# Kernel tuning notes

Measured on AMD Instinct MI355X. Metric: run time of the kernel, lower is better.

## Reference

```python
"""Hybrid bidirectional encoder block (parallel head groups, Hymba-style).

Per layer:
  x += 1/2 * SwiGLU_1(RMSNorm(x))                       (macaron half-step FFN)
  h  = RMSNorm(x); [A | B] = split(h @ w_in)             (one combined input projection)
     A: GQA, per-head q/k RMSNorm, 2-D axial rotary over the token grid, dense bidirectional,
        swept in 128-query blocks
     B: LongNet-style dilated sliding-window attention, 3 head groups with (window, dilation)
        (128,1), (512,4), (2048,16), centred windows, strided key gather, T5 relative bias,
        the groups combined per head slot by their softmax denominators
  x += concat(A, B) @ w_out                              (one output projection)
  x += CrossAttn(RMSNorm(x), RMSNorm(mem))               (4 heads into 256 memory tokens)
  x += 1/2 * SwiGLU_2(RMSNorm(x))
final RMSNorm.

Inputs:  x (BATCH, SEQ, D_MODEL) f32, mem (BATCH, 256, D_MODEL) f32, weights.
Output:  (BATCH, SEQ, D_MODEL).
"""
import jax, jax.numpy as jnp
from jax import lax
import numpy as np

D_MODEL = 2048
BATCH = 2
SEQ = 16384
DEPTH = 1

HEAD_DIM = 128
A_Q_HEADS = 8
A_KV_HEADS = 2
B_HEADS = 8
DIL_WINDOWS = (128, 512, 2048)
DIL_RATES = (1, 4, 16)
N_DIL = 3
MEM_TOKENS = 256
MEM_HEADS = 4
D_FF = 5632
NUM_BUCKETS = 32
MAX_DISTANCE = 1024
GRID_W = 64
ROPE_THETA = 10000.0
QBLOCK = 128
EPS = 1e-6
NEG = -1e30

A_Q_W = A_Q_HEADS * HEAD_DIM
A_KV_W = A_KV_HEADS * HEAD_DIM
B_W = B_HEADS * HEAD_DIM
IN_W = A_Q_W + 2 * A_KV_W + 3 * N_DIL * B_W
MIX_W = A_Q_W + B_W
MEM_W = MEM_HEADS * HEAD_DIM


def rms_norm(x, g):
    xf = x.astype(jnp.float32)
    y = xf * lax.rsqrt(jnp.mean(xf * xf, axis=-1, keepdims=True) + EPS)
    return (y * g.astype(jnp.float32)).astype(x.dtype)


def swiglu(h, w_gate, w_up, w_down):
    return (jax.nn.silu(h @ w_gate) * (h @ w_up)) @ w_down


def axial_rope_tables(seq_len):
    """cos/sin of shape (S, 2, HEAD_DIM//4): axis 0 = row, axis 1 = column."""
    rows = seq_len // GRID_W
    row = jnp.repeat(jnp.arange(rows), GRID_W).astype(jnp.float32)
    col = jnp.tile(jnp.arange(GRID_W), rows).astype(jnp.float32)
    nf = HEAD_DIM // 4
    inv_freq = ROPE_THETA ** (-jnp.arange(nf, dtype=jnp.float32) / nf)
    ang = jnp.stack([row[:, None] * inv_freq, col[:, None] * inv_freq], axis=1)
    return jnp.cos(ang), jnp.sin(ang)


def apply_axial_rope(x, cos, sin):
    """x (B,S,H,dh): first half of dh rotated by row angle, second half by column angle."""
    nf = HEAD_DIM // 4
    xs = x.astype(jnp.float32).reshape(*x.shape[:-1], 2, 2, nf)
    x1, x2 = xs[..., 0, :], xs[..., 1, :]
    c, s = cos[None, :, None], sin[None, :, None]
    out = jnp.stack([x1 * c - x2 * s, x2 * c + x1 * s], axis=-2)
    return out.reshape(x.shape).astype(x.dtype)


def t5_buckets(rel):
    """Bidirectional T5 bucket of relative position rel = key - query (static numpy ints)."""
    nb = NUM_BUCKETS // 2
    max_exact = nb // 2
    ret = (rel > 0).astype(np.int32) * nb
    n = np.abs(rel)
    large = max_exact + (np.log(np.maximum(n, 1) / max_exact)
                         / np.log(MAX_DISTANCE / max_exact) * (nb - max_exact)).astype(np.int32)
    large = np.minimum(large, nb - 1)
    return (ret + np.where(n < max_exact, n, large)).astype(np.int32)


def gqa_axial_attention(q, k, v, cos, sin, g_q, g_k):
    """q (B,S,Hq,dh), k/v (B,S,Hkv,dh); dense bidirectional, 128-query blocks."""
    bsz, seq_len = q.shape[:2]
    q = apply_axial_rope(rms_norm(q, g_q), cos, sin)
    k = apply_axial_rope(rms_norm(k, g_k), cos, sin)
    grp = A_Q_HEADS // A_KV_HEADS
    nblk = seq_len // QBLOCK
    qb = jnp.moveaxis(q.reshape(bsz, nblk, QBLOCK, A_KV_HEADS, grp, HEAD_DIM), 1, 0)
    scale = HEAD_DIM ** -0.5

    def block(qblk):
        s = jnp.einsum('bqkgd,bskd->bkgqs', qblk, k).astype(jnp.float32) * scale
        p = jax.nn.softmax(s, axis=-1).astype(v.dtype)
        return jnp.einsum('bkgqs,bskd->bqkgd', p, v)

    o = lax.map(block, qb)
    return jnp.moveaxis(o, 0, 1).reshape(bsz, seq_len, A_Q_W)


def dilated_group_attention(q, k, v, bias, dilation, side):
    """Centred dilated window: query t attends t + dilation*j, j in [-side, side].
    q/k/v (B,S,H,dh); bias (H, 2*side+1) f32. Returns o (B,S,H,dh) f32, lse (B,S,H) f32."""
    bsz, seq_len, nh, dh = q.shape
    offsets = dilation * jnp.arange(-side, side + 1)
    nblk = seq_len // QBLOCK
    qb = jnp.moveaxis(q.reshape(bsz, nblk, QBLOCK, nh, dh), 1, 0)
    starts = jnp.arange(nblk) * QBLOCK
    scale = dh ** -0.5

    def block(args):
        qblk, start = args
        idx = start + jnp.arange(QBLOCK)[:, None] + offsets[None, :]
        valid = (idx >= 0) & (idx < seq_len)
        idx = jnp.clip(idx, 0, seq_len - 1)
        kg = k[:, idx]
        vg = v[:, idx]
        s = jnp.einsum('bqhd,bqwhd->bhqw', qblk, kg).astype(jnp.float32) * scale
        s = jnp.where(valid[None, None], s + bias[None, :, None, :], NEG)
        m = jnp.max(s, axis=-1, keepdims=True)
        p = jnp.exp(s - m)
        l = jnp.sum(p, axis=-1)
        o = jnp.einsum('bhqw,bqwhd->bqhd', p.astype(vg.dtype), vg).astype(jnp.float32)
        o = o / jnp.transpose(l, (0, 2, 1))[..., None]
        lse = jnp.transpose(m[..., 0] + jnp.log(l), (0, 2, 1))
        return o, lse

    o, lse = lax.map(block, (qb, starts))
    o = jnp.moveaxis(o, 0, 1).reshape(bsz, seq_len, nh, dh)
    lse = jnp.moveaxis(lse, 0, 1).reshape(bsz, seq_len, nh)
    return o, lse


def dilated_mixture(q, k, v, rel_bias):
    """q/k/v (B,S,N_DIL,H,dh); groups combined per head slot by softmax denominators."""
    bsz, seq_len = q.shape[:2]
    outs, lses = [], []
    for g in range(N_DIL):
        side = DIL_WINDOWS[g] // (2 * DIL_RATES[g])
        rel = DIL_RATES[g] * np.arange(-side, side + 1)
        buckets = jnp.asarray(t5_buckets(rel))
        bias = rel_bias[:, g * B_HEADS:(g + 1) * B_HEADS].astype(jnp.float32)[buckets].T
        o, lse = dilated_group_attention(q[:, :, g], k[:, :, g], v[:, :, g], bias,
                                         DIL_RATES[g], side)
        outs.append(o)
        lses.append(lse)
    w = jax.nn.softmax(jnp.stack(lses, 0), axis=0)
    o = jnp.sum(w[..., None] * jnp.stack(outs, 0), axis=0)
    return o.reshape(bsz, seq_len, B_W).astype(q.dtype)


def memory_cross_attention(h, hm, w_q, w_kv, w_o):
    bsz, seq_len = h.shape[:2]
    q = (h @ w_q).reshape(bsz, seq_len, MEM_HEADS, HEAD_DIM)
    kv = hm @ w_kv
    k = kv[..., :MEM_W].reshape(bsz, -1, MEM_HEADS, HEAD_DIM)
    v = kv[..., MEM_W:].reshape(bsz, -1, MEM_HEADS, HEAD_DIM)
    s = jnp.einsum('bshd,bmhd->bhsm', q, k).astype(jnp.float32) * HEAD_DIM ** -0.5
    p = jax.nn.softmax(s, axis=-1).astype(v.dtype)
    o = jnp.einsum('bhsm,bmhd->bshd', p, v).reshape(bsz, seq_len, MEM_W)
    return o @ w_o


def setup_inputs(seed: int = 0) -> dict:
    key = jax.random.key(seed)
    ks = jax.random.split(key, 24)
    f32 = jnp.float32

    def dense(k, shape, fan_in):
        return jax.random.normal(k, shape, f32) * (fan_in ** -0.5)

    def gain(k, shape):
        return 1.0 + 0.05 * jax.random.normal(k, shape, f32)

    L = DEPTH
    return {
        "x": jax.random.normal(ks[0], (BATCH, SEQ, D_MODEL), f32),
        "mem": jax.random.normal(ks[1], (BATCH, MEM_TOKENS, D_MODEL), f32),
        "ffn1_norm": gain(ks[2], (L, D_MODEL)),
        "ffn1_w_gate": dense(ks[3], (L, D_MODEL, D_FF), D_MODEL),
        "ffn1_w_up": dense(ks[4], (L, D_MODEL, D_FF), D_MODEL),
        "ffn1_w_down": dense(ks[5], (L, D_FF, D_MODEL), D_FF),
        "mix_norm": gain(ks[6], (L, D_MODEL)),
        "w_in": dense(ks[7], (L, D_MODEL, IN_W), D_MODEL),
        "q_norm_a": gain(ks[8], (L, HEAD_DIM)),
        "k_norm_a": gain(ks[9], (L, HEAD_DIM)),
        "rel_bias": 0.1 * jax.random.normal(ks[10], (NUM_BUCKETS, N_DIL * B_HEADS), f32),
        "w_out": dense(ks[11], (L, MIX_W, D_MODEL), MIX_W),
        "mem_x_norm": gain(ks[12], (L, D_MODEL)),
        "mem_m_norm": gain(ks[13], (L, D_MODEL)),
        "w_q_mem": dense(ks[14], (L, D_MODEL, MEM_W), D_MODEL),
        "w_kv_mem": dense(ks[15], (L, D_MODEL, 2 * MEM_W), D_MODEL),
        "w_o_mem": dense(ks[16], (L, MEM_W, D_MODEL), MEM_W),
        "ffn2_norm": gain(ks[17], (L, D_MODEL)),
        "ffn2_w_gate": dense(ks[18], (L, D_MODEL, D_FF), D_MODEL),
        "ffn2_w_up": dense(ks[19], (L, D_MODEL, D_FF), D_MODEL),
        "ffn2_w_down": dense(ks[20], (L, D_FF, D_MODEL), D_FF),
        "final_norm": gain(ks[21], (D_MODEL,)),
    }


def reference(x, mem, ffn1_norm, ffn1_w_gate, ffn1_w_up, ffn1_w_down, mix_norm, w_in,
              q_norm_a, k_norm_a, rel_bias, w_out, mem_x_norm, mem_m_norm, w_q_mem,
              w_kv_mem, w_o_mem, ffn2_norm, ffn2_w_gate, ffn2_w_up, ffn2_w_down, final_norm):
    bsz, seq_len, _ = x.shape
    cos, sin = axial_rope_tables(seq_len)
    o_aq = A_Q_W
    o_ak = o_aq + A_KV_W
    o_av = o_ak + A_KV_W
    o_bq = o_av + N_DIL * B_W
    o_bk = o_bq + N_DIL * B_W
    for l in range(DEPTH):
        x = x + 0.5 * swiglu(rms_norm(x, ffn1_norm[l]), ffn1_w_gate[l], ffn1_w_up[l], ffn1_w_down[l])

        h = rms_norm(x, mix_norm[l])
        proj = h @ w_in[l]
        qa = proj[..., :o_aq].reshape(bsz, seq_len, A_Q_HEADS, HEAD_DIM)
        ka = proj[..., o_aq:o_ak].reshape(bsz, seq_len, A_KV_HEADS, HEAD_DIM)
        va = proj[..., o_ak:o_av].reshape(bsz, seq_len, A_KV_HEADS, HEAD_DIM)
        qb = proj[..., o_av:o_bq].reshape(bsz, seq_len, N_DIL, B_HEADS, HEAD_DIM)
        kb = proj[..., o_bq:o_bk].reshape(bsz, seq_len, N_DIL, B_HEADS, HEAD_DIM)
        vb = proj[..., o_bk:].reshape(bsz, seq_len, N_DIL, B_HEADS, HEAD_DIM)
        out_a = gqa_axial_attention(qa, ka, va, cos, sin, q_norm_a[l], k_norm_a[l])
        out_b = dilated_mixture(qb, kb, vb, rel_bias)
        x = x + jnp.concatenate([out_a, out_b], axis=-1) @ w_out[l]

        x = x + memory_cross_attention(rms_norm(x, mem_x_norm[l]), rms_norm(mem, mem_m_norm[l]),
                                       w_q_mem[l], w_kv_mem[l], w_o_mem[l])

        x = x + 0.5 * swiglu(rms_norm(x, ffn2_norm[l]), ffn2_w_gate[l], ffn2_w_up[l], ffn2_w_down[l])
    return rms_norm(x, final_norm)
```

## Files before the change

kernel.hip:

```cpp
#include <hip/hip_runtime.h>
#include <hip/hip_bf16.h>
#include <hip/hip_cooperative_groups.h>
#include <cstdio>
#include <cstdint>
#include <cmath>
namespace cg = cooperative_groups;

#ifndef ATT_SD0
#define ATT_SD0 2
#endif
#ifndef MK_N_LAUNCHES
#define MK_N_LAUNCHES 1
#endif

namespace pg8 {
#define PG8_LAS __attribute__((address_space(3)))
typedef unsigned short bf16_t;
typedef short bf16x8 __attribute__((ext_vector_type(8)));
typedef float f32x4 __attribute__((ext_vector_type(4)));
typedef unsigned u32x4 __attribute__((ext_vector_type(4)));
constexpr int BM = 256, BK = 64, HALF = 128, HTB = HALF * BK * 2, STAGE_BYTES = 8 * HTB, NXCD = 8, WGM = 8;

__host__ __device__ __forceinline__ int lds_byte(int r, int c) { const int st = (r >> 4) * 2 + (c >> 5), rr = r & 15, cc = c & 31, ob = rr * 64 + cc * 2; return st * 1024 + (ob ^ (((ob >> 9) & 1) << 5)); }
__host__ __device__ __forceinline__ void stage_rc(int b, int& R, int& C) { const int st = b / 1024, sb = b % 1024, swz = sb ^ (((sb >> 9) & 1) << 5); R = (st >> 1) * 16 + swz / 64; C = (st & 1) * 32 + (swz % 64) / 2; }
// ... 263 lines not shown
        if constexpr (ALIGN_EPI) { if (wr == 1) PG8_BAR; }
    }
    PG8_WAIT_V(0);
    if constexpr (!ALIGN_EPI) { if (wr == 0) PG8_BAR; }
    PG8_BAR;
#undef PG8_SA
#undef PG8_SB
#undef PG8_STAGE
#undef PG8_LDA
#undef PG8_LDB
#undef PG8_MMA
#undef PG8_WAIT_V
#undef PG8_WAIT_L
#undef PG8_BAR
#undef PG8_SCHED
}
}

namespace att {
using bf16 = __hip_bfloat16;
constexpr int D = 128, NW = 8, QBLK = 32, KVBLK = 64;
constexpr float SCALE = 0.088388347648318440f;
constexpr float THR = 8.f;
constexpr size_t SHM_V = KVBLK * D * 2, SHM_K = KVBLK * D * 2, SHM_ATTN = 2 * SHM_V + 2 * SHM_K + NW * 64 * 4;
constexpr int TAB_N = 640, TAB_PAD = 320;
using bf16x8 = __attribute__((ext_vector_type(8))) short;
using s16x4  = __attribute__((ext_vector_type(4))) short;
using f32x16 = __attribute__((ext_vector_type(16))) float;
using u32x4  = __attribute__((ext_vector_type(4))) unsigned;
#define KSWZ(row, colB) ((row) * 256 + ((colB) ^ (((row) & 7) << 4)))
#define SBAR() __builtin_amdgcn_sched_barrier(0)
__device__ __forceinline__ int crow(int r, int hi) { return (r & 3) + 8 * (r >> 2) + 4 * hi; }
__device__ __forceinline__ unsigned cvtpk(float lo, float hi) { unsigned r; asm volatile("v_cvt_pk_bf16_f32 %0, %1, %2" : "=v"(r) : "v"(lo), "v"(hi)); return r; }

__device__ __forceinline__ void partialSM(f32x16& p0, f32x16& p1, float& m_reg, float& mn, float& alpha) {
  constexpr float C = SCALE * 1.4426950408889634f;
  float pmax = p0[0];
#pragma unroll
  for (int r = 1; r < 16; ++r) pmax = fmaxf(pmax, p0[r]);
#pragma unroll
  for (int r = 0; r < 16; ++r) pmax = fmaxf(pmax, p1[r]);
  { auto rr = __builtin_amdgcn_permlane32_swap(__float_as_uint(pmax), __float_as_uint(pmax), false, false);
    pmax = fmaxf(__uint_as_float(rr[0]), __uint_as_float(rr[1])); }
  if (__builtin_expect(__all(pmax - m_reg <= THR / SCALE), 1)) { mn = m_reg; alpha = 1.f; }
  else { mn = fmaxf(m_reg, pmax); alpha = __builtin_amdgcn_exp2f((m_reg - mn) * C); m_reg = mn; }
  float mnC = -mn * C;
#pragma unroll
  for (int r = 0; r < 16; ++r) p0[r] = fmaf(p0[r], C, mnC);
#pragma unroll
  for (int r = 0; r < 16; ++r) p1[r] = fmaf(p1[r], C, mnC);
#pragma unroll
  for (int r = 0; r < 16; ++r) p0[r] = __builtin_amdgcn_exp2f(p0[r]);
}
__device__ __forceinline__ void finishSM(f32x16& p0, f32x16& p1, float alpha, float& l_reg, bf16x8& pa0, bf16x8& pa1, bf16x8& pa2, bf16x8& pa3) {
#pragma unroll
  for (int r = 0; r < 16; ++r) p1[r] = __builtin_amdgcn_exp2f(p1[r]);
  float ps = 0;
#pragma unroll
  for (int r = 0; r < 16; ++r) ps += p0[r];
#pragma unroll
  for (int r = 0; r < 16; ++r) ps += p1[r];
  { auto rr = __builtin_amdgcn_permlane32_swap(__float_as_uint(ps), __float_as_uint(ps), false, false);
    ps = __uint_as_float(rr[0]) + __uint_as_float(rr[1]); }
  l_reg = l_reg * alpha + ps;
#define PK4(P, BASE, OUT) do { unsigned a0 = cvtpk(P[BASE + 0], P[BASE + 1]), a1 = cvtpk(P[BASE + 2], P[BASE + 3]);   \
    unsigned b0 = cvtpk(P[BASE + 4], P[BASE + 5]), b1 = cvtpk(P[BASE + 6], P[BASE + 7]);                              \
    auto r0 = __builtin_amdgcn_permlane32_swap(a0, b0, false, false); auto r1 = __builtin_amdgcn_permlane32_swap(a1, b1, false, false); \
    u32x4 w = {r0[0], r1[0], r0[1], r1[1]}; OUT = *reinterpret_cast<bf16x8*>(&w); } while (0)
  PK4(p0, 0, pa0); PK4(p0, 8, pa1); PK4(p1, 0, pa2); PK4(p1, 8, pa3);
#undef PK4
}
__device__ __forceinline__ void qkt(f32x16& p0, f32x16& p1, const bf16* Ks, const bf16x8* qr, int r32, int hi) {
  p0 = f32x16{}; p1 = f32x16{};
#pragma unroll
  for (int d0 = 0; d0 < 8; ++d0) { int cb = (d0 * 16 + hi * 8) * 2;
    bf16x8 b0 = *reinterpret_cast<const bf16x8*>((const char*)Ks + KSWZ(r32, cb));
    bf16x8 b1 = *reinterpret_cast<const bf16x8*>((const char*)Ks + KSWZ(32 + r32, cb));
    p0 = __builtin_amdgcn_mfma_f32_32x32x16_bf16(b0, qr[d0], p0, 0, 0, 0);
    p1 = __builtin_amdgcn_mfma_f32_32x32x16_bf16(b1, qr[d0], p1, 0, 0, 0); }
}
__device__ __forceinline__ int v_st(int k, int c) { const int kk = (k & ~0xC) | ((k & 4) << 1) | ((k & 8) >> 1); return ((kk >> 3) * 4 + (c >> 5)) * 512 + ((kk & 7) * 32 + (c & 31)) * 2; }
__device__ __forceinline__ int v_rd_base(int lane) { return ((lane & 3) << 3) | (((lane >> 2) & 3) << 6) | (((lane >> 4) & 1) << 5) | (((lane >> 5) & 1) << 8); }
constexpr int v_rd_off(int d0, int ks, int half) { return d0 * 512 + ks * 4096 + half * 2048; }
template <int OFF> __device__ __forceinline__ s16x4 tr_read(int vb) {
  s16x4 r; asm volatile("ds_read_b64_tr_b16 %0, %1 offset:%2" : "=&v"(r) : "v"(vb), "i"(OFF) : "memory"); return r;
}
template <int D0> __device__ __forceinline__ void pv_one(f32x16& od, int vb, bf16x8 pa0, bf16x8 pa1, bf16x8 pa2, bf16x8 pa3) {
  const s16x4 l0 = tr_read<v_rd_off(D0, 0, 0)>(vb), h0 = tr_read<v_rd_off(D0, 0, 1)>(vb), l1 = tr_read<v_rd_off(D0, 1, 0)>(vb), h1 = tr_read<v_rd_off(D0, 1, 1)>(vb);
  const s16x4 l2 = tr_read<v_rd_off(D0, 2, 0)>(vb), h2 = tr_read<v_rd_off(D0, 2, 1)>(vb), l3 = tr_read<v_rd_off(D0, 3, 0)>(vb), h3 = tr_read<v_rd_off(D0, 3, 1)>(vb);
  asm volatile("s_waitcnt lgkmcnt(0)" ::: "memory"); SBAR();
#define PK(L, H) (bf16x8){L[0], L[1], L[2], L[3], H[0], H[1], H[2], H[3]}
  od = __builtin_amdgcn_mfma_f32_32x32x16_bf16(pa0, PK(l0, h0), od, 0, 0, 0);
  od = __builtin_amdgcn_mfma_f32_32x32x16_bf16(pa1, PK(l1, h1), od, 0, 0, 0);
  od = __builtin_amdgcn_mfma_f32_32x32x16_bf16(pa2, PK(l2, h2), od, 0, 0, 0);
  od = __builtin_amdgcn_mfma_f32_32x32x16_bf16(pa3, PK(l3, h3), od, 0, 0, 0);
#undef PK
}
__device__ __forceinline__ void pv_d0(f32x16* o, int vb, bf16x8 pa0, bf16x8 pa1, bf16x8 pa2, bf16x8 pa3) {
  pv_one<0>(o[0], vb, pa0, pa1, pa2, pa3); pv_one<1>(o[1], vb, pa0, pa1, pa2, pa3); pv_one<2>(o[2], vb, pa0, pa1, pa2, pa3); pv_one<3>(o[3], vb, pa0, pa1, pa2, pa3);
}

template <int MODE, bool QPREP = false>
__device__ __forceinline__ void attn_unit(const bf16* __restrict__ Qb, long ldq, const bf16* __restrict__ Kh, const bf16* __restrict__ Vh, long ldk,
                                          bf16* Ob, long ldo, int NT, char* lds, int kpos0, int npos, const float* tab, float* lse_out, long lse_stride, const float* qgain = nullptr, int qs0 = 0) {
  int tid = threadIdx.x; asm volatile("" : "+v"(tid));
  const int wid = __builtin_amdgcn_readfirstlane(tid >> 6), lane = tid & 63, r32 = lane & 31, hi = lane >> 5;
  constexpr int KOFF = (MODE == 0) ? 0 : (int)(2 * SHM_V), VOFF = (MODE == 0) ? 65536 : 0, WSOFF = (MODE == 0) ? (131072 + 1024) : (int)(2 * SHM_V + 2 * SHM_K);
  bf16* V_lds = (bf16*)(lds + VOFF); bf16* K_lds = (bf16*)(lds + KOFF);
  float* ws = (float*)(lds + WSOFF) + wid * 64; float* li_l = ws; float* al_l = ws + 32;
  float m_reg = -1e30f, l_reg = 0; f32x16 o[4] = {}; bf16x8 qr[8];
  const bf16* Qw = Qb + (long)(wid * QBLK + r32) * ldq + hi * 8;
#pragma unroll
  for (int d0 = 0; d0 < 8; ++d0) qr[d0] = *reinterpret_cast<const bf16x8*>(Qw + d0 * 16);
  if constexpr (QPREP) {
    float x[8][8]; float ssq = 0.f;
#pragma unroll
    for (int d0 = 0; d0 < 8; ++d0)
#pragma unroll
      for (int j = 0; j < 8; ++j) { x[d0][j] = __builtin_bit_cast(float, (unsigned)(unsigned short)qr[d0][j] << 16); ssq += x[d0][j] * x[d0][j]; }
    { auto rr = __builtin_amdgcn_permlane32_swap(__float_as_uint(ssq), __float_as_uint(ssq), false, false); ssq = __uint_as_float(rr[0]) + __uint_as_float(rr[1]); }
    const float rstd = 1.0f / sqrtf(ssq * (1.0f / 128.0f) + 1e-6f);
    const int sq = qs0 + wid * QBLK + r32;
#pragma unroll
    for (int aa = 0; aa < 2; ++aa) { const float pos = (float)(aa == 0 ? (sq >> 6) : (sq & 63));
#pragma unroll
      for (int dd = 0; dd < 2; ++dd) { const int d0 = aa * 4 + dd;
#pragma unroll
        for (int j = 0; j < 8; ++j) { const int i = 16 * dd + 8 * hi + j; const int e1 = aa * 64 + i;
          const float rev = pos * exp2f(-(float)i * 0.41524101186092029f) * 0.15915494309189535f;
          const float sn = __builtin_amdgcn_sinf(rev), cs = __builtin_amdgcn_cosf(rev);
          const float y1 = x[d0][j] * rstd * qgain[e1], y2 = x[d0 + 2][j] * rstd * qgain[e1 + 32];
          x[d0][j] = y1 * cs - y2 * sn; x[d0 + 2][j] = y2 * cs + y1 * sn; } } }
#pragma unroll
    for (int d0 = 0; d0 < 8; ++d0) { u32x4 w = {cvtpk(x[d0][0], x[d0][1]), cvtpk(x[d0][2], x[d0][3]), cvtpk(x[d0][4], x[d0][5]), cvtpk(x[d0][6], x[d0][7])}; qr[d0] = *reinterpret_cast<bf16x8*>(&w); }
  }
  const int sr = tid >> 4, sc = (tid & 15) * 8, vst0 = v_st(sr, sc), vst1 = vst0 + 8192;
  const int vb0 = (int)(uintptr_t)V_lds + v_rd_base(lane);
  const int qrel = wid * QBLK + r32;
  constexpr int SD = (MODE == 0) ? ATT_SD0 : 2;
  struct { bf16x8 vs0, vs1, ks0, ks1; } sr_[SD];
  const unsigned soff0 = (unsigned)(sr * (int)ldk + sc) * 2u, soff1 = soff0 + (unsigned)(32 * (int)ldk) * 2u;
#define KPOS(j) ((MODE == 1) ? ((kpos0 + (j) * KVBLK >= 0 && kpos0 + (j) * KVBLK < npos) ? (kpos0 + (j) * KVBLK) : 0) : ((j) * KVBLK))
#define SLOAD(i, j) do { const size_t kb_ = (size_t)KPOS(j) * (size_t)ldk * 2; const char* Kt_ = (const char*)Kh + kb_; const char* Vt_ = (const char*)Vh + kb_; \
    sr_[i].vs0 = *reinterpret_cast<const bf16x8*>(Vt_ + soff0); sr_[i].vs1 = *reinterpret_cast<const bf16x8*>(Vt_ + soff1); \
    sr_[i].ks0 = *reinterpret_cast<const bf16x8*>(Kt_ + soff0); sr_[i].ks1 = *reinterpret_cast<const bf16x8*>(Kt_ + soff1); } while (0)
#define SWRITE(b, i) do { *(bf16x8*)((char*)V_lds + (b) * SHM_V + vst0) = sr_[i].vs0;          \
    *(bf16x8*)((char*)V_lds + (b) * SHM_V + vst1) = sr_[i].vs1; int kc = sc * 2;               \
    *(bf16x8*)((char*)K_lds + (b) * SHM_K + KSWZ(sr, kc)) = sr_[i].ks0;                       \
    *(bf16x8*)((char*)K_lds + (b) * SHM_K + KSWZ(32 + sr, kc)) = sr_[i].ks1; } while (0)
#define SWAIT() do { if constexpr (SD == 2) asm volatile("s_waitcnt vmcnt(4)" ::: "memory"); else asm volatile("s_waitcnt vmcnt(0)" ::: "memory"); } while (0)
#define RESC(a) do { if (__any((a) < 1.f)) { if (hi == 0) al_l[r32] = (a); asm volatile("s_waitcnt lgkmcnt(0)" ::: "memory"); \
    _Pragma("unroll") for (int d = 0; d < 4; ++d) _Pragma("unroll") for (int r = 0; r < 16; ++r) o[d][r] *= al_l[crow(r, hi)]; } } while (0)
#define BIASM(P0, P1, j) do { if constexpr (MODE == 1) { const int kp_ = kpos0 + (j) * KVBLK; \
    if (kp_ >= 0 && kp_ < npos) { const float* tb_ = tab + ((j) * KVBLK - 64 + 4 * hi - qrel + TAB_PAD); \
      _Pragma("unroll") for (int r = 0; r < 16; ++r) { P0[r] += tb_[(r & 3) + 8 * (r >> 2)]; P1[r] += tb_[32 + (r & 3) + 8 * (r >> 2)]; } } \
    else { _Pragma("unroll") for (int r = 0; r < 16; ++r) { P0[r] = -INFINITY; P1[r] = -INFINITY; } } } } while (0)
  if constexpr (MODE == 1) {
    f32x16 pA0, pA1; float mnA, alA; bf16x8 pa0, pa1, pa2, pa3;
    const int jlo = wid >> 1;
    SLOAD(0, 0); SLOAD(1, 1);
    for (int j = 0; j < NT; j += 2) {
      SWRITE(0, 0); __syncthreads();
      if (j + 2 < NT) SLOAD(0, j + 2);
      if (j >= jlo && j <= jlo + 2) {
        qkt(pA0, pA1, K_lds, qr, r32, hi); BIASM(pA0, pA1, j); partialSM(pA0, pA1, m_reg, mnA, alA);
        RESC(alA);
        finishSM(pA0, pA1, alA, l_reg, pa0, pa1, pa2, pa3); SBAR();
        pv_d0(o, vb0, pa0, pa1, pa2, pa3);
      }
      SWRITE(1, 1); __syncthreads();
      if (j + 3 < NT) SLOAD(1, j + 3);
      if (j + 1 >= jlo && j + 1 <= jlo + 2) {
        qkt(pA0, pA1, (bf16*)((char*)K_lds + SHM_K), qr, r32, hi); BIASM(pA0, pA1, j + 1); partialSM(pA0, pA1, m_reg, mnA, alA);
        RESC(alA);
        finishSM(pA0, pA1, alA, l_reg, pa0, pa1, pa2, pa3); SBAR();
        pv_d0(o, vb0 + (int)SHM_V, pa0, pa1, pa2, pa3);
      }
    }
  } else {
  f32x16 pA0, pA1, pB0, pB1; float mnA, mnB, alA, alB; bf16x8 pa0, pa1, pa2, pa3;
  bf16x8 pv0_, pv1_, pv2_, pv3_, pk0_, pk1_, pk2_, pk3_;
  const int NP = NT >> 1;
  const unsigned rstep = (unsigned)(32 * (int)ldk) * 2u;
#define PLOADK(pp) do { const size_t kb_ = (size_t)(pp) * 128 * (size_t)ldk * 2; const char* Kt_ = (const char*)Kh + kb_ + soff0; \
    pk0_ = *reinterpret_cast<const bf16x8*>(Kt_); pk1_ = *reinterpret_cast<const bf16x8*>(Kt_ + rstep); pk2_ = *reinterpret_cast<const bf16x8*>(Kt_ + 2 * rstep); pk3_ = *reinterpret_cast<const bf16x8*>(Kt_ + 3 * rstep); } while (0)
#define PLOADV(pp) do { const size_t kb_ = (size_t)(pp) * 128 * (size_t)ldk * 2; const char* Vt_ = (const char*)Vh + kb_ + soff0; \
    pv0_ = *reinterpret_cast<const bf16x8*>(Vt_); pv1_ = *reinterpret_cast<const bf16x8*>(Vt_ + rstep); pv2_ = *reinterpret_cast<const bf16x8*>(Vt_ + 2 * rstep); pv3_ = *reinterpret_cast<const bf16x8*>(Vt_ + 3 * rstep); } while (0)
#define PLOAD(pp) do { PLOADK(pp); PLOADV(pp); } while (0)
#define PWRITE(c) do { const int kc = sc * 2; char* vb_ = (char*)V_lds + (c) * 32768; char* kb2_ = (char*)K_lds + (c) * 32768; \
    *(bf16x8*)(vb_ + vst0) = pv0_; *(bf16x8*)(vb_ + vst1) = pv1_; *(bf16x8*)(vb_ + 16384 + vst0) = pv2_; *(bf16x8*)(vb_ + 16384 + vst1) = pv3_; \
    *(bf16x8*)(kb2_ + KSWZ(sr, kc)) = pk0_; *(bf16x8*)(kb2_ + KSWZ(32 + sr, kc)) = pk1_; *(bf16x8*)(kb2_ + 16384 + KSWZ(sr, kc)) = pk2_; *(bf16x8*)(kb2_ + 16384 + KSWZ(32 + sr, kc)) = pk3_; } while (0)
#define KSUB(c, sb) ((bf16*)((char*)K_lds + (c) * 32768 + (sb) * 16384))
#define VSUB(c, sb) (vb0 + (c) * 32768 + (sb) * 16384)
  PLOAD(0); asm volatile("s_waitcnt vmcnt(0)" ::: "memory"); PWRITE(0); __syncthreads();
  qkt(pA0, pA1, KSUB(0, 0), qr, r32, hi); partialSM(pA0, pA1, m_reg, mnA, alA);
#define PAIR_FULL(c, oc, NEXTP) do { \
    SBAR(); PLOADK(NEXTP); qkt(pB0, pB1, KSUB(c, 1), qr, r32, hi); \
    finishSM(pA0, pA1, alA, l_reg, pa0, pa1, pa2, pa3); SBAR(); \
    PLOADV(NEXTP); \
    pv_d0(o, VSUB(c, 0), pa0, pa1, pa2, pa3); partialSM(pB0, pB1, m_reg, mnB, alB); \
    RESC(alB); \
    PWRITE(oc); \
    __syncthreads(); \
    SBAR(); qkt(pA0, pA1, KSUB(oc, 0), qr, r32, hi); \
    finishSM(pB0, pB1, alB, l_reg, pa0, pa1, pa2, pa3); SBAR(); \
    pv_d0(o, VSUB(c, 1), pa0, pa1, pa2, pa3); partialSM(pA0, pA1, m_reg, mnA, alA); \
    RESC(alA); \
    __syncthreads(); } while (0)
  for (int p = 0; p + 2 < NP; p += 2) {
    PAIR_FULL(0, 1, p + 1);
    PAIR_FULL(1, 0, p + 2);
  }
  PAIR_FULL(0, 1, NP - 1);
  { SBAR(); qkt(pB0, pB1, KSUB(1, 1), qr, r32, hi);
    finishSM(pA0, pA1, alA, l_reg, pa0, pa1, pa2, pa3); SBAR();
    pv_d0(o, VSUB(1, 0), pa0, pa1, pa2, pa3); partialSM(pB0, pB1, m_reg, mnB, alB);
    RESC(alB);
    finishSM(pB0, pB1, alB, l_reg, pa0, pa1, pa2, pa3); SBAR();
    pv_d0(o, VSUB(1, 1), pa0, pa1, pa2, pa3); }
#undef PAIR_FULL
#undef PLOAD
#undef PLOADK
#undef PLOADV
#undef PWRITE
#undef KSUB
#undef VSUB
  }
  if (hi == 0) li_l[r32] = l_reg; asm volatile("s_waitcnt lgkmcnt(0)" ::: "memory");
  if constexpr (MODE == 1) { if (hi == 0) lse_out[(long)(wid * QBLK + r32) * lse_stride] = m_reg * SCALE + __logf(l_reg); }
  float rli[16];
#pragma unroll
  for (int r = 0; r < 16; ++r) rli[r] = __builtin_amdgcn_rcpf(li_l[crow(r, hi)]);
  bf16* Ow = Ob + (long)(wid * QBLK) * ldo;
#pragma unroll
  for (int r = 0; r < 16; ++r) { const int orow = crow(r, hi);
#pragma unroll
    for (int d0 = 0; d0 < 4; ++d0) Ow[(long)orow * ldo + d0 * 32 + r32] = __float2bfloat16(o[d0][r] * rli[r]); }
  __syncthreads();
#undef KPOS
#undef SLOAD
#undef SWRITE
#undef SWAIT
#undef RESC
#undef BIASM
}
#undef SBAR
}

constexpr int NWAVES = 8;
constexpr int DM = 2048, BATCH = 2, SEQ = 16384, MTOK = BATCH * SEQ, DFF = 5632, INW = 10752, MEMT = 256, MEMW = 512;
constexpr int O_QA = 0, O_KA = 1024, O_VA = 1280, O_QB = 1536, O_KB = 4608, O_VB = 7680;
constexpr float EPS = 1e-6f;
constexpr size_t MiB = 1u << 20;
constexpr size_t WS_WGU1 = 1 * MiB, WS_WD1 = WS_WGU1 + 44 * MiB, WS_WGU2 = WS_WD1 + 22 * MiB, WS_WD2 = WS_WGU2 + 44 * MiB, WS_WIN = WS_WD2 + 22 * MiB,
                 WS_WOUT = WS_WIN + 42 * MiB, WS_WQM = WS_WOUT + 8 * MiB, WS_WKVM = WS_WQM + 2 * MiB, WS_WOM = WS_WKVM + 4 * MiB, WS_HM = WS_WOM + 2 * MiB,
                 WS_KVM = WS_HM + 2 * MiB, WS_LSE = WS_KVM + 1 * MiB, WS_H = 200 * MiB, WS_PROJ = 328 * MiB, WS_END = 1000 * MiB;
static_assert(WS_LSE + 3 * MiB <= WS_H, "ws map");
constexpr size_t WS_ACT = WS_PROJ, WS_QM = WS_PROJ, WS_OM = WS_PROJ + 32 * MiB;
constexpr int RING_BYTES = 131072, LDS_BYTES = 131072 + 1024 + 2048;
constexpr int NPH = 17;

typedef unsigned short bf16r;
typedef float f32x4 __attribute__((ext_vector_type(4)));
typedef unsigned v4u __attribute__((ext_vector_type(4)));
#define LAS __attribute__((address_space(3)))

__device__ __forceinline__ unsigned f2bf(float f) { unsigned u = __builtin_bit_cast(unsigned, f); return (u + 0x7fffu + ((u >> 16) & 1u)) >> 16; }
__device__ __forceinline__ unsigned pk2(float lo, float hi) { return f2bf(lo) | (f2bf(hi) << 16); }
__device__ __forceinline__ float bf2f(unsigned short b) { return __builtin_bit_cast(float, (unsigned)b << 16); }
// ... 143 lines not shown
#define WOM ((bf16r*)(ws + WS_WOM))
#define HM ((bf16r*)(ws + WS_HM))
#define KVM ((bf16r*)(ws + WS_KVM))
#define LSE ((float*)(ws + WS_LSE))
#define H ((bf16r*)(ws + WS_H))
#define PROJ ((bf16r*)(ws + WS_PROJ))
#define ACT ((bf16r*)(ws + WS_ACT))
#define QM ((bf16r*)(ws + WS_QM))
#define OM ((bf16r*)(ws + WS_OM))
#define MIX ((bf16r*)out)
#define PCNT ((unsigned*)(ws + 32768))
#define SS ((float*)(ws + 65536))
#define XB2 ((bf16r*)(ws + WS_PROJ + 64 * MiB))
    const int lo = args.ph_lo, hi = args.ph_hi;
#ifndef PH_MASK
#define PH_MASK 0x1ffff
#endif
#define IN(k) (((PH_MASK >> (k)) & 1) && lo <= (k) && (k) < hi)
    volatile LAS unsigned* MISC = (volatile LAS unsigned*)(ldsl + RING_BYTES);
    if (tid < 16) MISC[tid] = 0u;
    __syncthreads();
    unsigned* barw = (unsigned*)ws;
    XcdBarrier xb; xb.bar = barw; xb.x = 0; xb.st = MISC;
#define SEAM(k) do { if (IN(k) && IN((k) + 1) && MK_N_LAUNCHES == 1) { if ((k) == 0) { cg::this_grid().sync(); xb = xcd_barrier_post(barw, MISC); } else { xcd_barrier(xb); } } } while (0)

    if (IN(0)) {
        if (bx == 0) { for (int t = tid; t < XCD_BAR_WORDS; t += NWAVES * 64) barw[t] = 0u; }
        LAS float* scr = (LAS float*)(ldsl + wave * 16384);
        constexpr int I_FG = (DM / 64) * (DFF / 32), I_FD = (DFF / 64) * (DM / 32), I_IN = (DM / 64) * (INW / 32), I_OUT = (DM / 64) * (DM / 32),
                      I_QM = (DM / 64) * (MEMW / 32), I_KVM = (DM / 64) * (2 * MEMW / 32), I_OM = (MEMW / 64) * (DM / 32);
        constexpr int NITEMS = 4 * I_FG + 2 * I_FD + I_IN + I_OUT + I_QM + I_KVM + I_OM;
        for (int it = gw; it < NITEMS; it += NGW) {
            int r = it;
            if (r < I_FG) { transpose_mat(args.in[I_F1G], DM, DFF, WGU1, 1, r, scr, lane); continue; } r -= I_FG;
            if (r < I_FG) { transpose_mat(args.in[I_F1U], DM, DFF, WGU1, 2, r, scr, lane); continue; } r -= I_FG;
            if (r < I_FD) { transpose_mat(args.in[I_F1D], DFF, DM, WD1, 0, r, scr, lane); continue; } r -= I_FD;
            if (r < I_IN) { transpose_mat(args.in[I_WIN], DM, INW, WIN, 0, r, scr, lane, args.in[I_MIXN]); continue; } r -= I_IN;
            if (r < I_OUT) { transpose_mat(args.in[I_WOUT], DM, DM, WOUT, 0, r, scr, lane); continue; } r -= I_OUT;
            if (r < I_QM) { transpose_mat(args.in[I_WQM], DM, MEMW, WQM, 0, r, scr, lane, args.in[I_MXN]); continue; } r -= I_QM;
            if (r < I_KVM) { transpose_mat(args.in[I_WKVM], DM, 2 * MEMW, WKVM, 0, r, scr, lane); continue; } r -= I_KVM;
            if (r < I_OM) { transpose_mat(args.in[I_WOM], MEMW, DM, WOM, 0, r, scr, lane); continue; } r -= I_OM;
            if (r < I_FG) { transpose_mat(args.in[I_F2G], DM, DFF, WGU2, 1, r, scr, lane, args.in[I_F2N]); continue; } r -= I_FG;
            if (r < I_FG) { transpose_mat(args.in[I_F2U], DM, DFF, WGU2, 2, r, scr, lane, args.in[I_F2N]); continue; } r -= I_FG;
            transpose_mat(args.in[I_F2D], DFF, DM, WD2, 0, r, scr, lane);
        }
        for (int i = gw * 64 + lane; i < 4 * MTOK; i += NGW * 64) SS[i] = 0.f;
        for (int i = gw * 64 + lane; i < 128 * 64; i += NGW * 64) PCNT[i] = 0u;
        for (int m = gw; m < MTOK; m += NGW) rms_row_bf16(args.in[I_X] + (size_t)m * DM, args.in[I_F1N], H + (size_t)m * DM, lane);
        for (int m = gw; m < BATCH * MEMT; m += NGW) rms_row_bf16(args.in[I_MEM] + (size_t)m * DM, args.in[I_MMN], HM + (size_t)m * DM, lane);
        __syncthreads();
    }
    SEAM(0);
    if (IN(1)) {
        { pg8::Gemm g{H, WGU1, MTOK, 2 * DFF, DM}; pg8::StaticOrder S; S.init(MTOK, 2 * DFF, G, bx, 4);
          pg8::EpiSwiGLU<false> E{ACT, DFF, nullptr};
          pg8::gemm_phase<pg8::EpiSwiGLU<false>, pg8::StaticOrder, true, true>(ldsl, g, S, E); }
        { pg8::Gemm g{HM, WKVM, BATCH * MEMT, 2 * MEMW, DM}; pg8::StaticOrder S; S.init(BATCH * MEMT, 2 * MEMW, G, bx);
          pg8::EpiBf16<false> E{KVM, 2 * MEMW, nullptr};
          pg8::gemm_phase<pg8::EpiBf16<false>, pg8::StaticOrder, true, true>(ldsl, g, S, E); }
    }
    SEAM(1);
    if (IN(2)) {
        pg8::Gemm g{ACT, WD1, MTOK, DM, DFF}; pg8::StaticOrder S; S.init(MTOK, DM, G, bx, 4);
        pg8::EpiRes<false, false, true> E{args.in[I_X], nullptr, nullptr, H, SS, DM, 0.5f};
        pg8::gemm_phase<pg8::EpiRes<false, false, true>, pg8::StaticOrder, true, true>(ldsl, g, S, E);
    }
    SEAM(2);
    if (IN(4)) {
        pg8::Gemm g{H, WIN, MTOK, INW, DM}; pg8::StaticOrder S; S.init(MTOK, INW, G, bx, 4);
        pg8::EpiBf16<true> E{PROJ, INW, SS};
        pg8::gemm_phase<pg8::EpiBf16<true>, pg8::StaticOrder, true, true>(ldsl, g, S, E);
    }
    SEAM(4);
    if (IN(5)) {
        const int hh = lane >> 5, a = (lane >> 4) & 1, i = (lane & 15) * 2;
        const float invf0 = exp2f(-(float)i * 0.41524101186092029f), invf1 = exp2f(-(float)(i + 1) * 0.41524101186092029f);
        const float* qn = args.in[I_QN] + a * 64 + i; const float* kn = args.in[I_KN] + a * 64 + i;
        const float gq1a = qn[0], gq1b = qn[1], gq2a = qn[32], gq2b = qn[33], gk1a = kn[0], gk1b = kn[1], gk2a = kn[32], gk2b = kn[33];
        for (int row = gw; row < MTOK; row += NGW) {
            const int s = row & (SEQ - 1);
            const float pos = (float)(a == 0 ? (s >> 6) : (s & 63));
            const float rev0 = pos * invf0 * 0.15915494309189535f, rev1 = pos * invf1 * 0.15915494309189535f;
            const float sn0 = __builtin_amdgcn_sinf(rev0), cs0 = __builtin_amdgcn_cosf(rev0), sn1 = __builtin_amdgcn_sinf(rev1), cs1 = __builtin_amdgcn_cosf(rev1);
            unsigned* prow = (unsigned*)(PROJ + (size_t)row * INW + a * 64 + i);
#pragma unroll
            for (int it = 4; it < 5; ++it) {
                unsigned* p = prow + (it * 2 + hh) * 64;
                const unsigned u1 = p[0], u2 = p[16];
                const float x1a = __builtin_bit_cast(float, u1 << 16), x1b = __builtin_bit_cast(float, u1 & 0xffff0000u);
                const float x2a = __builtin_bit_cast(float, u2 << 16), x2b = __builtin_bit_cast(float, u2 & 0xffff0000u);
                float ss = (x1a * x1a + x1b * x1b) + (x2a * x2a + x2b * x2b);
#pragma unroll
                for (int o = 1; o < 32; o <<= 1) ss += __shfl_xor(ss, o);
                const float rstd = 1.0f / sqrtf(ss * (1.f / 128.f) + EPS);
                const bool isq = it < 4;
                const float y1a = x1a * rstd * (isq ? gq1a : gk1a), y1b = x1b * rstd * (isq ? gq1b : gk1b);
                const float y2a = x2a * rstd * (isq ? gq2a : gk2a), y2b = x2b * rstd * (isq ? gq2b : gk2b);
                p[0] = pk2(y1a * cs0 - y2a * sn0, y1b * cs1 - y2b * sn1);
                p[16] = pk2(y2a * cs0 + y1a * sn0, y2b * cs1 + y1b * sn1);
            }
        }
    }
    SEAM(5);
    if (IN(6)) {
        const att::bf16* P = (const att::bf16*)PROJ;
        int u0, ustep, uend;
        if (G % 8 == 0) { const int per = G / 8, x = vcu / per, j = vcu % per; u0 = x * 128 + j; ustep = per; uend = x * 128 + 128; }
        else { u0 = bx; ustep = G; uend = 1024; }
        float* tab = (float*)((char*)lds + att::SHM_ATTN);
        const int bper = (3072 + G - 1) / G; int gh_prev = -1;
        const int bu0 = vcu * bper, bu1 = (bu0 + bper < 3072) ? bu0 + bper : 3072;
        const int nA = (uend > u0) ? (uend - u0 + ustep - 1) / ustep : 0;
        const int bchunk = (nA > 0) ? (bper + nA - 1) / nA : bper;
        const int nBc = (bu1 > bu0) ? (bu1 - bu0 + bchunk - 1) / bchunk : 0;
        const int nsteps = 2 * (nA > nBc ? nA : nBc), par = vcu & 1;
        for (int step = 0; step < nsteps; ++step) {
            const int k = step >> 1;
            if (((step + par) & 1) == 0) {
                const int u = u0 + k * ustep;
                if (k < nA && u < uend) {
                    const int combo = u >> 8, b = combo >> 1, kvh = combo & 1, hq = kvh * 4 + ((u >> 6) & 3), qb = u & 63;
                    const size_t rowq = (size_t)b * SEQ + (size_t)qb * 256;
// ... 21 lines not shown
    }
    SEAM(6);
    if (IN(7)) {
        for (int m = gw; m < MTOK; m += NGW) {
#pragma unroll
            for (int j = 0; j < 2; ++j) {
                const int e = j * 512 + lane * 8, h = e >> 7;
                const float l0 = LSE[((size_t)0 * MTOK + m) * 8 + h], l1 = LSE[((size_t)1 * MTOK + m) * 8 + h], l2 = LSE[((size_t)2 * MTOK + m) * 8 + h];
                const float mx = fmaxf(l0, fmaxf(l1, l2)); float w0 = __expf(l0 - mx), w1 = __expf(l1 - mx), w2 = __expf(l2 - mx);
                const float inv = 1.0f / (w0 + w1 + w2); w0 *= inv; w1 *= inv; w2 *= inv;
                const bf16r* p = PROJ + (size_t)m * INW + O_QB + e;
                const v4u a0 = *(const v4u*)p, a1 = *(const v4u*)(p + 1024), a2 = *(const v4u*)(p + 2048);
                v4u o;
#pragma unroll
                for (int q = 0; q < 4; ++q) {
                    const float x0 = __builtin_bit_cast(float, a0[q] << 16), y0 = __builtin_bit_cast(float, a0[q] & 0xffff0000u);
                    const float x1 = __builtin_bit_cast(float, a1[q] << 16), y1 = __builtin_bit_cast(float, a1[q] & 0xffff0000u);
                    const float x2 = __builtin_bit_cast(float, a2[q] << 16), y2 = __builtin_bit_cast(float, a2[q] & 0xffff0000u);
                    o[q] = pk2(w0 * x0 + w1 * x1 + w2 * x2, w0 * y0 + w1 * y1 + w2 * y2);
                }
                *(v4u*)(MIX + (size_t)m * DM + 1024 + e) = o;
            }
        }
    }
    SEAM(7);
    if (IN(8)) {
        pg8::Gemm g{MIX, WOUT, MTOK, DM, DM}; pg8::StaticOrder S; S.init(MTOK, DM, G, bx, 4);
        pg8::EpiRes<true, false, true> E{nullptr, H, nullptr, XB2, SS + MTOK, DM, 1.0f};
        pg8::gemm_phase<pg8::EpiRes<true, false, true>, pg8::StaticOrder, true, true>(ldsl, g, S, E);
    }
    SEAM(8);
    if (IN(10)) {
        pg8::Gemm g{XB2, WQM, MTOK, MEMW, DM}; pg8::StaticOrder S; S.init(MTOK, MEMW, G, bx);
        pg8::EpiBf16<true> E{QM, MEMW, SS + MTOK};
        pg8::gemm_phase<pg8::EpiBf16<true>, pg8::StaticOrder, true, true>(ldsl, g, S, E);
    }
    SEAM(10);
    if (IN(11)) {
        for (int u = vcu; u < 512; u += G) {
            const int qb = u >> 2, h = u & 3; const size_t rowq = (size_t)qb * 256; const int b = (int)(rowq / SEQ);
            const att::bf16* kv = (const att::bf16*)KVM + (size_t)b * MEMT * (2 * MEMW);
            att::attn_unit<0>((const att::bf16*)QM + rowq * MEMW + h * 128, MEMW, kv + h * 128, kv + MEMW + h * 128, 2 * MEMW,
                              (att::bf16*)OM + rowq * MEMW + h * 128, MEMW, MEMT / 64, (char*)lds, 0, 0, nullptr, nullptr, 0);
        }
    }
    SEAM(11);
    if (IN(12)) {
        pg8::Gemm g{OM, WOM, MTOK, DM, MEMW}; pg8::StaticOrder S; S.init(MTOK, DM, G, bx, 4);
        pg8::EpiRes<true, false, true> E{nullptr, XB2, nullptr, H, SS + 2 * MTOK, DM, 1.0f};
        pg8::gemm_phase<pg8::EpiRes<true, false, true>, pg8::StaticOrder, true, true>(ldsl, g, S, E);
    }
    SEAM(12);
    if (IN(14)) {
        pg8::Gemm g{H, WGU2, MTOK, 2 * DFF, DM}; pg8::StaticOrder S; S.init(MTOK, 2 * DFF, G, bx, 4);
        pg8::EpiSwiGLU<true> E{ACT, DFF, SS + 2 * MTOK};
        pg8::gemm_phase<pg8::EpiSwiGLU<true>, pg8::StaticOrder, true, true>(ldsl, g, S, E);
    }
    SEAM(14);
    if (IN(15)) {
        pg8::Gemm g{ACT, WD2, MTOK, DM, DFF}; pg8::StaticOrder S; S.init(MTOK, DM, G, bx, 4);
        pg8::EpiFinal E{H, out, SS + 3 * MTOK, PCNT, args.in[I_FIN], DM, 0.5f, (unsigned)(DM / 256)};
        pg8::gemm_phase<pg8::EpiFinal, pg8::StaticOrder, true, true>(ldsl, g, S, E);
    }
#undef IN
#undef SEAM
}

extern "C" void kernel_launch(void* const* d_in, const int* in_sizes, int n_in, void* d_out, int out_size, void* d_ws, size_t ws_size, hipStream_t stream) {
    static int grid = 0;
    if (grid == 0) {
        if (n_in != 22 || in_sizes[0] != MTOK * DM || out_size != MTOK * DM || ws_size < WS_END) {
            fprintf(stderr, "kernel_launch: unexpected shapes: n_in %d in0 %d out %d ws %zu (need >= %zu)\n", n_in, n_in > 0 ? in_sizes[0] : -1, out_size, ws_size, (size_t)WS_END); grid = -1; return; }
        int dev = 0, cus = 0, per_cu = 0;
        if (hipGetDevice(&dev) != hipSuccess || hipDeviceGetAttribute(&cus, hipDeviceAttributeMultiprocessorCount, dev) != hipSuccess) { fprintf(stderr, "kernel_launch: device query failed\n"); grid = -1; return; }
        if (hipFuncSetAttribute((const void*)mk_fwd, hipFuncAttributeMaxDynamicSharedMemorySize, LDS_BYTES) != hipSuccess) { fprintf(stderr, "kernel_launch: hipFuncSetAttribute failed\n"); grid = -1; return; }
        if (hipOccupancyMaxActiveBlocksPerMultiprocessor(&per_cu, (const void*)mk_fwd, NWAVES * 64, LDS_BYTES) != hipSuccess || per_cu < 1) { fprintf(stderr, "kernel_launch: occupancy query gave %d\n", per_cu); per_cu = 1; }
        (void)hipGetLastError();
        grid = cus * 1;
        fprintf(stderr, "kernel_launch: grid %d (cus %d, per_cu %d)\n", grid, cus, per_cu);
    }
    if (grid < 0) return;
    Args a{};
    for (int i = 0; i < 22; ++i) a.in[i] = (const float*)d_in[i];
    a.out = (float*)d_out; a.ws = (unsigned char*)d_ws;
    if (MK_N_LAUNCHES == 1) {
        a.ph_lo = 0; a.ph_hi = NPH;
        void* kargs[] = {&a};
        hipError_t e = hipLaunchCooperativeKernel((const void*)mk_fwd, dim3(grid), dim3(NWAVES * 64), kargs, LDS_BYTES, stream);
        if (e != hipSuccess) fprintf(stderr, "kernel_launch: cooperative launch failed: %s (grid %d)\n", hipGetErrorString(e), grid);
    } else {
        for (int p = 0; p < NPH; ++p) {
            a.ph_lo = p; a.ph_hi = p + 1;
            hipLaunchKernelGGL(mk_fwd, dim3(grid), dim3(NWAVES * 64), LDS_BYTES, stream, a);
        }
        hipError_t e = hipPeekAtLastError();
        if (e != hipSuccess) fprintf(stderr, "kernel_launch: launch failed: %s\n", hipGetErrorName(e));
    }
}
```

Measured before the change: 8.661 ms.

## Interleave softmax exp2 with PV MFMAs and drop GEMM ordering argument

In the attention inner loop, the partial softmax is split so the max, rescale and scaling happen first. The exp2 of the first half of the scores is then spread between the PV MFMA instructions, so transcendental VALU work can overlap with matrix-core work. Separately, three large GEMM phases (both gate/up projections and the input projection) now call the static tile-order init without the trailing argument 4, changing the tile scheduling order. These are two unrelated tweaks; the interleave may raise register pressure or interact badly with compiler scheduling.

```diff
diff --git a/kernel.hip b/kernel.hip
--- a/kernel.hip
+++ b/kernel.hip
@@ -339,6 +339,23 @@
 #pragma unroll
   for (int r = 0; r < 16; ++r) p0[r] = __builtin_amdgcn_exp2f(p0[r]);
 }
+__device__ __forceinline__ void partialSM_pre(f32x16& p0, f32x16& p1, float& m_reg, float& mn, float& alpha) {
+  constexpr float C = SCALE * 1.4426950408889634f;
+  float pmax = p0[0];
+#pragma unroll
+  for (int r = 1; r < 16; ++r) pmax = fmaxf(pmax, p0[r]);
+#pragma unroll
+  for (int r = 0; r < 16; ++r) pmax = fmaxf(pmax, p1[r]);
+  { auto rr = __builtin_amdgcn_permlane32_swap(__float_as_uint(pmax), __float_as_uint(pmax), false, false);
+    pmax = fmaxf(__uint_as_float(rr[0]), __uint_as_float(rr[1])); }
+  if (__builtin_expect(__all(pmax - m_reg <= THR / SCALE), 1)) { mn = m_reg; alpha = 1.f; }
+  else { mn = fmaxf(m_reg, pmax); alpha = __builtin_amdgcn_exp2f((m_reg - mn) * C); m_reg = mn; }
+  float mnC = -mn * C;
+#pragma unroll
+  for (int r = 0; r < 16; ++r) p0[r] = fmaf(p0[r], C, mnC);
+#pragma unroll
+  for (int r = 0; r < 16; ++r) p1[r] = fmaf(p1[r], C, mnC);
+}
 __device__ __forceinline__ void finishSM(f32x16& p0, f32x16& p1, float alpha, float& l_reg, bf16x8& pa0, bf16x8& pa1, bf16x8& pa2, bf16x8& pa3) {
 #pragma unroll
   for (int r = 0; r < 16; ++r) p1[r] = __builtin_amdgcn_exp2f(p1[r]);
@@ -382,6 +399,24 @@
   od = __builtin_amdgcn_mfma_f32_32x32x16_bf16(pa2, PK(l2, h2), od, 0, 0, 0);
   od = __builtin_amdgcn_mfma_f32_32x32x16_bf16(pa3, PK(l3, h3), od, 0, 0, 0);
 #undef PK
+}
+template <int D0> __device__ __forceinline__ void pv_one_sm(f32x16& od, int vb, bf16x8 pa0, bf16x8 pa1, bf16x8 pa2, bf16x8 pa3, f32x16& P) {
+  const s16x4 l0 = tr_read<v_rd_off(D0, 0, 0)>(vb), h0 = tr_read<v_rd_off(D0, 0, 1)>(vb), l1 = tr_read<v_rd_off(D0, 1, 0)>(vb), h1 = tr_read<v_rd_off(D0, 1, 1)>(vb);
+  const s16x4 l2 = tr_read<v_rd_off(D0, 2, 0)>(vb), h2 = tr_read<v_rd_off(D0, 2, 1)>(vb), l3 = tr_read<v_rd_off(D0, 3, 0)>(vb), h3 = tr_read<v_rd_off(D0, 3, 1)>(vb);
+  asm volatile("s_waitcnt lgkmcnt(0)" ::: "memory"); SBAR();
+#define PK(L, H) (bf16x8){L[0], L[1], L[2], L[3], H[0], H[1], H[2], H[3]}
+  od = __builtin_amdgcn_mfma_f32_32x32x16_bf16(pa0, PK(l0, h0), od, 0, 0, 0);
+  P[4 * D0 + 0] = __builtin_amdgcn_exp2f(P[4 * D0 + 0]);
+  od = __builtin_amdgcn_mfma_f32_32x32x16_bf16(pa1, PK(l1, h1), od, 0, 0, 0);
+  P[4 * D0 + 1] = __builtin_amdgcn_exp2f(P[4 * D0 + 1]);
+  od = __builtin_amdgcn_mfma_f32_32x32x16_bf16(pa2, PK(l2, h2), od, 0, 0, 0);
+  P[4 * D0 + 2] = __builtin_amdgcn_exp2f(P[4 * D0 + 2]);
+  od = __builtin_amdgcn_mfma_f32_32x32x16_bf16(pa3, PK(l3, h3), od, 0, 0, 0);
+  P[4 * D0 + 3] = __builtin_amdgcn_exp2f(P[4 * D0 + 3]);
+#undef PK
+}
+__device__ __forceinline__ void pv_d0_sm(f32x16* o, int vb, bf16x8 pa0, bf16x8 pa1, bf16x8 pa2, bf16x8 pa3, f32x16& P) {
+  pv_one_sm<0>(o[0], vb, pa0, pa1, pa2, pa3, P); pv_one_sm<1>(o[1], vb, pa0, pa1, pa2, pa3, P); pv_one_sm<2>(o[2], vb, pa0, pa1, pa2, pa3, P); pv_one_sm<3>(o[3], vb, pa0, pa1, pa2, pa3, P);
 }
 __device__ __forceinline__ void pv_d0(f32x16* o, int vb, bf16x8 pa0, bf16x8 pa1, bf16x8 pa2, bf16x8 pa3) {
   pv_one<0>(o[0], vb, pa0, pa1, pa2, pa3); pv_one<1>(o[1], vb, pa0, pa1, pa2, pa3); pv_one<2>(o[2], vb, pa0, pa1, pa2, pa3); pv_one<3>(o[3], vb, pa0, pa1, pa2, pa3);
@@ -485,13 +520,13 @@
     SBAR(); PLOADK(NEXTP); qkt(pB0, pB1, KSUB(c, 1), qr, r32, hi); \
     finishSM(pA0, pA1, alA, l_reg, pa0, pa1, pa2, pa3); SBAR(); \
     PLOADV(NEXTP); \
-    pv_d0(o, VSUB(c, 0), pa0, pa1, pa2, pa3); partialSM(pB0, pB1, m_reg, mnB, alB); \
+    partialSM_pre(pB0, pB1, m_reg, mnB, alB); pv_d0_sm(o, VSUB(c, 0), pa0, pa1, pa2, pa3, pB0); \
     RESC(alB); \
     PWRITE(oc); \
     __syncthreads(); \
     SBAR(); qkt(pA0, pA1, KSUB(oc, 0), qr, r32, hi); \
     finishSM(pB0, pB1, alB, l_reg, pa0, pa1, pa2, pa3); SBAR(); \
-    pv_d0(o, VSUB(c, 1), pa0, pa1, pa2, pa3); partialSM(pA0, pA1, m_reg, mnA, alA); \
+    partialSM_pre(pA0, pA1, m_reg, mnA, alA); pv_d0_sm(o, VSUB(c, 1), pa0, pa1, pa2, pa3, pA0); \
     RESC(alA); \
     __syncthreads(); } while (0)
   for (int p = 0; p + 2 < NP; p += 2) {
@@ -501,7 +536,7 @@
   PAIR_FULL(0, 1, NP - 1);
   { SBAR(); qkt(pB0, pB1, KSUB(1, 1), qr, r32, hi);
     finishSM(pA0, pA1, alA, l_reg, pa0, pa1, pa2, pa3); SBAR();
-    pv_d0(o, VSUB(1, 0), pa0, pa1, pa2, pa3); partialSM(pB0, pB1, m_reg, mnB, alB);
+    partialSM_pre(pB0, pB1, m_reg, mnB, alB); pv_d0_sm(o, VSUB(1, 0), pa0, pa1, pa2, pa3, pB0);
     RESC(alB);
     finishSM(pB0, pB1, alB, l_reg, pa0, pa1, pa2, pa3); SBAR();
     pv_d0(o, VSUB(1, 1), pa0, pa1, pa2, pa3); }
@@ -751,7 +786,7 @@
     }
     SEAM(0);
     if (IN(1)) {
-        { pg8::Gemm g{H, WGU1, MTOK, 2 * DFF, DM}; pg8::StaticOrder S; S.init(MTOK, 2 * DFF, G, bx, 4);
+        { pg8::Gemm g{H, WGU1, MTOK, 2 * DFF, DM}; pg8::StaticOrder S; S.init(MTOK, 2 * DFF, G, bx);
           pg8::EpiSwiGLU<false> E{ACT, DFF, nullptr};
           pg8::gemm_phase<pg8::EpiSwiGLU<false>, pg8::StaticOrder, true, true>(ldsl, g, S, E); }
         { pg8::Gemm g{HM, WKVM, BATCH * MEMT, 2 * MEMW, DM}; pg8::StaticOrder S; S.init(BATCH * MEMT, 2 * MEMW, G, bx);
@@ -766,7 +801,7 @@
     }
     SEAM(2);
     if (IN(4)) {
-        pg8::Gemm g{H, WIN, MTOK, INW, DM}; pg8::StaticOrder S; S.init(MTOK, INW, G, bx, 4);
+        pg8::Gemm g{H, WIN, MTOK, INW, DM}; pg8::StaticOrder S; S.init(MTOK, INW, G, bx);
         pg8::EpiBf16<true> E{PROJ, INW, SS};
         pg8::gemm_phase<pg8::EpiBf16<true>, pg8::StaticOrder, true, true>(ldsl, g, S, E);
     }
@@ -894,7 +929,7 @@
     }
     SEAM(12);
     if (IN(14)) {
-        pg8::Gemm g{H, WGU2, MTOK, 2 * DFF, DM}; pg8::StaticOrder S; S.init(MTOK, 2 * DFF, G, bx, 4);
+        pg8::Gemm g{H, WGU2, MTOK, 2 * DFF, DM}; pg8::StaticOrder S; S.init(MTOK, 2 * DFF, G, bx);
         pg8::EpiSwiGLU<true> E{ACT, DFF, SS + 2 * MTOK};
         pg8::gemm_phase<pg8::EpiSwiGLU<true>, pg8::StaticOrder, true, true>(ldsl, g, S, E);
     }
```

Result: no change. 8.641 ms (-0.2%).
